# Kernel tuning notes

Hardware: AMD Instinct MI355X
Metric: run time of the kernel (lower is better)

Reference implementation:

```python
import math
import jax, jax.numpy as jnp
from jax import lax

D_MODEL = 1024
BATCH = 8
SEQ = 4096
DEPTH = 2

CTX_LEN = 256
GRID_W = 64
Q_BLOCK = 128
ROPE_BASE = 10000.0
EPS = 1e-6

GQA_HEADS = 8
GQA_KV_HEADS = 2
GQA_HEAD_DIM = 64
MLA_HEADS = 8
MLA_Q_RANK = 256
MLA_KV_RANK = 128
MLA_NOPE_DIM = 64
MLA_ROPE_DIM = 32
MLA_V_DIM = 64
ATTN_WIDTH = GQA_HEADS * GQA_HEAD_DIM + MLA_HEADS * MLA_V_DIM
ATTN_SPLITS = (GQA_HEADS * GQA_HEAD_DIM, GQA_KV_HEADS * GQA_HEAD_DIM, GQA_KV_HEADS * GQA_HEAD_DIM,
               MLA_Q_RANK, MLA_KV_RANK, MLA_ROPE_DIM, ATTN_WIDTH)
ATTN_IN = (GQA_HEADS + 2 * GQA_KV_HEADS) * GQA_HEAD_DIM + MLA_Q_RANK + MLA_KV_RANK + MLA_ROPE_DIM + ATTN_WIDTH
HY_WIDTH = D_MODEL
HY_ORDER = 2
HY_SHORT = 3
HY_BANDS = 16
HY_EMB = 1 + 2 * HY_BANDS
HY_FFN = 64
HY_FAST_DECAY = 0.3
HY_SLOW_DECAY = 1.5
HY_DECAY_TARGET = 1e-2


def _f32(a):
    return a.astype(jnp.float32)


def split_cols(p, sizes):
    out, start = [], 0
    for n in sizes:
        out.append(p[..., start:start + n])
        start += n
    return out


def rms_norm(x, w):
    xf = _f32(x)
    y = xf * lax.rsqrt(jnp.mean(xf * xf, axis=-1, keepdims=True) + EPS)
    return (y * _f32(w)).astype(x.dtype)


def modulate(x, norm_w, shift, scale):
    return rms_norm(x, norm_w) * (1 + scale) + shift


def axial_rope_tables(n_tokens, rot_dim):
    n_rows = n_tokens // GRID_W
    rows = jnp.repeat(jnp.arange(n_rows, dtype=jnp.int32), GRID_W)
    cols = jnp.tile(jnp.arange(GRID_W, dtype=jnp.int32), n_rows)
    quarter = rot_dim // 4
    inv_freq = ROPE_BASE ** (-jnp.arange(quarter, dtype=jnp.float32) / quarter)
    ang_r = _f32(rows)[:, None] * inv_freq
    ang_c = _f32(cols)[:, None] * inv_freq
    return (jnp.cos(ang_r), jnp.sin(ang_r), jnp.cos(ang_c), jnp.sin(ang_c))


def rotate_pairs(x, cos, sin):
    a, b = jnp.split(x, 2, axis=-1)
    return jnp.concatenate([a * cos - b * sin, b * cos + a * sin], axis=-1)


def apply_axial_rope(x, tables):
    cr, sr, cc, sc = (t[:, None, :].astype(x.dtype) for t in tables)
    xr, xc = jnp.split(x, 2, axis=-1)
    return jnp.concatenate([rotate_pairs(xr, cr, sr), rotate_pairs(xc, cc, sc)], axis=-1)


def block_attention(q, k, v, scale):
    B, Lq, Hkv, G, d = q.shape
    nb = Lq // Q_BLOCK
    kf, vf = _f32(k), _f32(v)
    qb = jnp.moveaxis(q.reshape(B, nb, Q_BLOCK, Hkv, G, d), 1, 0)

    def one_block(qi):
        s = jnp.einsum("bqhgd,bkhd->bhgqk", _f32(qi), kf) * scale
        p = jax.nn.softmax(s, axis=-1)
        return jnp.einsum("bhgqk,bkhe->bqhge", p, vf)

    o = lax.map(one_block, qb)
    return jnp.moveaxis(o, 0, 1).reshape(B, Lq, Hkv * G, v.shape[-1]).astype(v.dtype)


def attn_project(h, w_in, q_norm_w, k_norm_w, cq_norm_w, ckv_norm_w, w_uq, w_ukv, rope_a, rope_m):
    B, L, _ = h.shape
    q_a, k_a, v_a, c_q, c_kv, k_pe, gate = split_cols(h @ w_in, ATTN_SPLITS)
    q_a = rms_norm(q_a.reshape(B, L, GQA_HEADS, GQA_HEAD_DIM), q_norm_w)
    k_a = rms_norm(k_a.reshape(B, L, GQA_KV_HEADS, GQA_HEAD_DIM), k_norm_w)
    v_a = v_a.reshape(B, L, GQA_KV_HEADS, GQA_HEAD_DIM)
    q_m = (rms_norm(c_q, cq_norm_w) @ w_uq).reshape(B, L, MLA_HEADS, MLA_NOPE_DIM + MLA_ROPE_DIM)
    kv_m = (rms_norm(c_kv, ckv_norm_w) @ w_ukv).reshape(B, L, MLA_HEADS, MLA_NOPE_DIM + MLA_V_DIM)
    q_nope, q_pe = q_m[..., :MLA_NOPE_DIM], q_m[..., MLA_NOPE_DIM:]
    k_nope, v_m = kv_m[..., :MLA_NOPE_DIM], kv_m[..., MLA_NOPE_DIM:]
    k_pe = k_pe.reshape(B, L, 1, MLA_ROPE_DIM)
    if rope_a is not None:
        q_a = apply_axial_rope(q_a, rope_a)
        k_a = apply_axial_rope(k_a, rope_a)
        q_pe = apply_axial_rope(q_pe, rope_m)
        k_pe = apply_axial_rope(k_pe, rope_m)
    q_m = jnp.concatenate([q_nope, q_pe], axis=-1)
    k_m = jnp.concatenate([k_nope, jnp.broadcast_to(k_pe, (B, L, MLA_HEADS, MLA_ROPE_DIM))], axis=-1)
    return q_a, k_a, v_a, q_m, k_m, v_m, gate


def attn_mixer(h_lat, h_ctx, w_in, q_norm_w, k_norm_w, cq_norm_w, ckv_norm_w, w_uq, w_ukv, w_out, with_ctx_out):
    L = h_lat.shape[1]
    rope_a = axial_rope_tables(L, GQA_HEAD_DIM)
    rope_m = axial_rope_tables(L, MLA_ROPE_DIM)
    lq_a, lk_a, lv_a, lq_m, lk_m, lv_m, l_gate = attn_project(
        h_lat, w_in, q_norm_w, k_norm_w, cq_norm_w, ckv_norm_w, w_uq, w_ukv, rope_a, rope_m)
    cq_a, ck_a, cv_a, cq_m, ck_m, cv_m, c_gate = attn_project(
        h_ctx, w_in, q_norm_w, k_norm_w, cq_norm_w, ckv_norm_w, w_uq, w_ukv, None, None)

    def mix(q_a, q_m, gate, k_a, v_a, k_m, v_m):
        B, Lq = q_a.shape[:2]
        o_a = block_attention(q_a.reshape(B, Lq, GQA_KV_HEADS, GQA_HEADS // GQA_KV_HEADS, GQA_HEAD_DIM),
                              k_a, v_a, GQA_HEAD_DIM ** -0.5)
        o_m = block_attention(q_m[:, :, :, None, :], k_m, v_m, (MLA_NOPE_DIM + MLA_ROPE_DIM) ** -0.5)
        o = jnp.concatenate([o_a.reshape(B, Lq, -1), o_m.reshape(B, Lq, -1)], axis=-1)
        return (o * jax.nn.silu(gate)) @ w_out

    y_lat = mix(lq_a, lq_m, l_gate,
                jnp.concatenate([ck_a, lk_a], axis=1), jnp.concatenate([cv_a, lv_a], axis=1),
                jnp.concatenate([ck_m, lk_m], axis=1), jnp.concatenate([cv_m, lv_m], axis=1))
    y_ctx = mix(cq_a, cq_m, c_gate, ck_a, cv_a, ck_m, cv_m) if with_ctx_out else None
    return y_lat, y_ctx


def hyena_filters(L, w1, b1, w2, b2, w3, b3, freq):
    t = jnp.linspace(0.0, 1.0, L, dtype=jnp.float32)[:, None]
    w = (2.0 * math.pi / L) * jnp.arange(L, dtype=jnp.float32)[:, None]
    bands = jnp.linspace(1e-4, HY_BANDS - 1, HY_BANDS, dtype=jnp.float32)
    emb = jnp.concatenate([t, jnp.cos(w * bands), -jnp.sin(w * bands)], axis=-1)
    hid = jnp.sin(_f32(freq) * (emb @ _f32(w1) + _f32(b1)))
    hid = jnp.sin(_f32(freq) * (hid @ _f32(w2) + _f32(b2)))
    h = (hid @ _f32(w3) + _f32(b3)).reshape(L, HY_ORDER, 2, HY_WIDTH)
    max_decay = math.log(HY_DECAY_TARGET) / HY_FAST_DECAY
    min_decay = math.log(HY_DECAY_TARGET) / HY_SLOW_DECAY
    deltas = jnp.linspace(min_decay, max_decay, HY_WIDTH, dtype=jnp.float32)
    h = h * jnp.exp(-t * jnp.abs(deltas))[:, None, None, :]
    fwd, bwd = h[:, :, 0], h[:, :, 1]
    kern = jnp.concatenate([fwd, jnp.zeros((1, HY_ORDER, HY_WIDTH), jnp.float32), bwd[:0:-1]], axis=0)
    kern = kern / jnp.sum(jnp.abs(kern), axis=0, keepdims=True)
    return jnp.fft.rfft(kern, axis=0)


def long_conv(u, k_f, skip):
    L = u.shape[1]
    uf = _f32(u)
    y = jnp.fft.irfft(jnp.fft.rfft(uf, n=2 * L, axis=1) * k_f, n=2 * L, axis=1)[:, :L]
    return (y + uf * _f32(skip)).astype(u.dtype)


def short_conv(u, w, b):
    L = u.shape[1]
    pad = HY_SHORT // 2
    up = jnp.pad(u, ((0, 0), (pad, pad), (0, 0)))
    return sum(up[:, j:j + L] * w[j] for j in range(HY_SHORT)) + b


def hyena_mixer(h, w_in, conv_w, conv_b, f_w1, f_b1, f_w2, f_b2, f_w3, f_b3, freq, skip, w_out):
    L = h.shape[1]
    p = h @ w_in
    u = short_conv(p[..., :(HY_ORDER + 1) * HY_WIDTH], conv_w, conv_b)
    gate = p[..., (HY_ORDER + 1) * HY_WIDTH:]
    parts = jnp.split(u, HY_ORDER + 1, axis=-1)
    k_f = hyena_filters(L, f_w1, f_b1, f_w2, f_b2, f_w3, f_b3, freq)
    z = parts[0]
    for o in range(HY_ORDER):
        z = parts[o + 1] * long_conv(z, k_f[:, o], skip[o])
    return (z * jax.nn.silu(gate)) @ w_out


def setup_inputs(seed: int = 0) -> dict:
    key = jax.random.key(seed)
    ks = jax.random.split(key, 32)
    n_attn = (DEPTH + 1) // 2
    n_hy = DEPTH // 2
    f32 = jnp.float32

    def nrm(k, shape, fan_in):
        return jax.random.normal(k, shape, f32) * fan_in ** -0.5

    def gain(k, shape):
        return 1.0 + 0.05 * jax.random.normal(k, shape, f32)

    def small(k, shape, s=0.02):
        return s * jax.random.normal(k, shape, f32)

    return {
        "x": jax.random.normal(ks[0], (BATCH, SEQ, D_MODEL), f32),
        "c": jax.random.normal(ks[1], (BATCH, D_MODEL), f32),
        "ctx": jax.random.normal(ks[2], (BATCH, CTX_LEN, D_MODEL), f32),
        "c_ctx": jax.random.normal(ks[3], (D_MODEL,), f32),
        "ada_w": nrm(ks[4], (DEPTH, D_MODEL, 3 * D_MODEL), D_MODEL),
        "ada_b": small(ks[5], (DEPTH, 3 * D_MODEL)),
        "norm_w": gain(ks[6], (DEPTH, D_MODEL)),
        "attn_w_in": nrm(ks[7], (n_attn, D_MODEL, ATTN_IN), D_MODEL),
        "attn_q_norm": gain(ks[8], (n_attn, GQA_HEAD_DIM)),
        "attn_k_norm": gain(ks[9], (n_attn, GQA_HEAD_DIM)),
        "mla_q_norm": gain(ks[10], (n_attn, MLA_Q_RANK)),
        "mla_kv_norm": gain(ks[11], (n_attn, MLA_KV_RANK)),
        "mla_w_uq": nrm(ks[12], (n_attn, MLA_Q_RANK, MLA_HEADS * (MLA_NOPE_DIM + MLA_ROPE_DIM)), MLA_Q_RANK),
        "mla_w_ukv": nrm(ks[13], (n_attn, MLA_KV_RANK, MLA_HEADS * (MLA_NOPE_DIM + MLA_V_DIM)), MLA_KV_RANK),
        "attn_w_out": nrm(ks[14], (n_attn, ATTN_WIDTH, D_MODEL), ATTN_WIDTH),
        "hy_w_in": nrm(ks[15], (n_hy, D_MODEL, (HY_ORDER + 2) * HY_WIDTH), D_MODEL),
        "hy_conv_w": nrm(ks[16], (n_hy, HY_SHORT, (HY_ORDER + 1) * HY_WIDTH), HY_SHORT),
        "hy_conv_b": small(ks[17], (n_hy, (HY_ORDER + 1) * HY_WIDTH)),
        "hy_ffn_w1": nrm(ks[18], (n_hy, HY_EMB, HY_FFN), HY_EMB),
        "hy_ffn_b1": small(ks[19], (n_hy, HY_FFN), 0.1),
        "hy_ffn_w2": nrm(ks[20], (n_hy, HY_FFN, HY_FFN), HY_FFN),
        "hy_ffn_b2": small(ks[21], (n_hy, HY_FFN), 0.1),
        "hy_ffn_w3": nrm(ks[22], (n_hy, HY_FFN, HY_ORDER * 2 * HY_WIDTH), HY_FFN),
        "hy_ffn_b3": small(ks[23], (n_hy, HY_ORDER * 2 * HY_WIDTH), 0.1),
        "hy_freq": gain(ks[24], (n_hy, HY_FFN)),
        "hy_skip": small(ks[25], (n_hy, HY_ORDER, HY_WIDTH), 0.1),
        "hy_w_out": nrm(ks[26], (n_hy, HY_WIDTH, D_MODEL), HY_WIDTH),
        "final_norm_w": gain(ks[27], (D_MODEL,)),
    }


def reference(x, c, ctx, c_ctx, ada_w, ada_b, norm_w, attn_w_in, attn_q_norm, attn_k_norm,
              mla_q_norm, mla_kv_norm, mla_w_uq, mla_w_ukv, attn_w_out, hy_w_in, hy_conv_w, hy_conv_b,
              hy_ffn_w1, hy_ffn_b1, hy_ffn_w2, hy_ffn_b2, hy_ffn_w3, hy_ffn_b3, hy_freq, hy_skip,
              hy_w_out, final_norm_w):
    last_attn = (DEPTH - 1) - ((DEPTH - 1) % 2)
    s_lat = jax.nn.silu(c)
# ... rest of the reference not shown
```

## Files before the change

kernel.hip:

```cpp
#include <hip/hip_runtime.h>
#include <hip/hip_cooperative_groups.h>
#include <cstdio>
#include <cstdint>
namespace cg = cooperative_groups;

#ifndef MK_LAUNCHES
#define MK_LAUNCHES 1
#endif

#ifndef PROBE_REPEAT
#define PROBE_REPEAT -1
#endif
#ifndef DBG_SKIP
#define DBG_SKIP 0
#endif
#define DEV __device__ __forceinline__
typedef unsigned short bf16_t;
typedef short bf16x8 __attribute__((ext_vector_type(8)));
typedef short s16x4 __attribute__((ext_vector_type(4)));
typedef float f32x16 __attribute__((ext_vector_type(16)));
typedef float f32x4 __attribute__((ext_vector_type(4)));
typedef float f32x2 __attribute__((ext_vector_type(2)));
typedef unsigned u32x4 __attribute__((ext_vector_type(4)));
typedef unsigned u32x2 __attribute__((ext_vector_type(2)));
// ... 857 lines not shown
    const bf16_t* kbase = Kp + (size_t)b * LK * ldk + kcol; const bf16_t* vbase = Vp + (size_t)b * LK * ldv + vcol;
    constexpr bool K2 = (KCH * 64 > 512);
    const bool k2 = K2 && (tid + 512 < KCH * 64);
    const int kr0 = tid / KCH, kc0 = tid % KCH, kr1 = k2 ? (tid + 512) / KCH : kr0, kc1 = k2 ? (tid + 512) % KCH : kc0;
    const int vr = tid >> 3, vc = tid & 7;
    u32x4 skX0, skX1 = {0u, 0u, 0u, 0u}, svX;
#define A_LOADK(t, S) do { const int tt_ = (t) < NT ? (t) : NT - 1; const size_t kp_ = (size_t)tt_ * 64; sk##S##0 = *(const u32x4*)(kbase + (kp_ + kr0) * ldk + kc0 * 8); if (K2) sk##S##1 = *(const u32x4*)(kbase + (kp_ + kr1) * ldk + kc1 * 8); } while (0)
#define A_LOADV(t, S) do { const int tt_ = (t) < NT ? (t) : NT - 1; sv##S = *(const u32x4*)(vbase + ((size_t)tt_ * 64 + vr) * ldv + vc * 8); } while (0)
#define A_STOREK(slot, S) do { char* b_ = lds + (slot) * KB; *(u32x4*)(b_ + kr0 * KRS + kc0 * 16) = sk##S##0; if (K2) *(u32x4*)(b_ + kr1 * KRS + kc1 * 16) = sk##S##1; } while (0)
#define A_STOREV(slot, S) do { *(u32x4*)(lds + VOFF + (slot) * VB + vr * VRS + vc * 16) = sv##S; } while (0)
    f32x16 o0, o1, negm;
#pragma unroll
    for (int r = 0; r < 16; ++r) { o0[r] = 0.f; o1[r] = 0.f; negm[r] = 0.f; }
    asm volatile("" : "+v"(negm));
    float mhat = 0.f, l_run = 0.f;
    const int g1 = (lane >> 4) & 1, tq = (lane & 15) >> 2, tp = lane & 3;
    const int vt_off = VOFF + (4 * hi + tq) * VRS + (16 * g1 + 4 * tp) * 2;
    const int kf_off = l31 * KRS + hi * 16;
#define A_QK(P0, P1, slot) do { const char* kb_ = lds + (slot) * KB + kf_off; \
        _Pragma("unroll") for (int ks = 0; ks < NKS; ++ks) { \
            const bf16x8 ka = *(const bf16x8*)(kb_ + ks * 32); const bf16x8 kb2 = *(const bf16x8*)(kb_ + 32 * KRS + ks * 32); \
            if (ks == 0) { P0 = __builtin_amdgcn_mfma_f32_32x32x16_bf16(ka, qf[0], negm, 0, 0, 0); P1 = __builtin_amdgcn_mfma_f32_32x32x16_bf16(kb2, qf[0], negm, 0, 0, 0); } \
            else { P0 = __builtin_amdgcn_mfma_f32_32x32x16_bf16(ka, qf[ks], P0, 0, 0, 0); P1 = __builtin_amdgcn_mfma_f32_32x32x16_bf16(kb2, qf[ks], P1, 0, 0, 0); } } } while (0)
    A_LOADK(0, X); A_LOADV(0, X); A_STOREK(0, X); A_STOREV(0, X); A_LOADK(1, X); A_STOREK(1, X);
    __syncthreads();
    f32x16 pA0, pA1, pB0, pB1;
#pragma unroll
    for (int r = 0; r < 16; ++r) { pB0[r] = 0.f; pB1[r] = 0.f; }
    A_QK(pA0, pA1, 0);
#define A_STEP(P0, P1, N0, N1, t, SL, SS) do { \
        A_LOADK((t) + 2, SL); A_LOADV((t) + 1, SL); \
        __builtin_amdgcn_s_setprio(1); A_QK(N0, N1, ((t) + 1) & 1); __builtin_amdgcn_s_setprio(0); \
        float a_ = fmaxf(fmaxf(P0[0], P0[1]), P1[0]), c_ = fmaxf(fmaxf(P0[2], P0[3]), P1[1]); a_ = fmaxf(fmaxf(a_, P1[2]), P1[3]); \
        _Pragma("unroll") for (int r = 4; r < 16; r += 4) { a_ = fmaxf(fmaxf(a_, P0[r]), P0[r + 1]); c_ = fmaxf(fmaxf(c_, P0[r + 2]), P0[r + 3]); a_ = fmaxf(fmaxf(a_, P1[r]), P1[r + 1]); c_ = fmaxf(fmaxf(c_, P1[r + 2]), P1[r + 3]); } \
        const float rm = swapmax32(fmaxf(a_, c_)); \
        if ((t) == 0 || __any(rm > THR)) { \
            const float dl = ((t) == 0) ? rm : fmaxf(rm, 0.f); mhat += dl; \
            _Pragma("unroll") for (int r = 0; r < 16; ++r) { P0[r] -= dl; P1[r] -= dl; N0[r] -= dl; N1[r] -= dl; } \
            if ((t) != 0) { const float f = __builtin_amdgcn_exp2f(-dl); l_run *= f; _Pragma("unroll") for (int r = 0; r < 16; ++r) { o0[r] *= f; o1[r] *= f; } } \
            _Pragma("unroll") for (int r = 0; r < 16; ++r) negm[r] = -mhat; asm volatile("" : "+v"(negm)); } \
        float ls = 0.f; \
        _Pragma("unroll") for (int r = 0; r < 16; ++r) { P0[r] = __builtin_amdgcn_exp2f(P0[r]); P1[r] = __builtin_amdgcn_exp2f(P1[r]); ls += P0[r] + P1[r]; } \
        l_run += ls; \
        u32x4 pw[4]; \
        pw[0] = (u32x4){pk2(P0[0], P0[1]), pk2(P0[2], P0[3]), pk2(P0[4], P0[5]), pk2(P0[6], P0[7])}; \
        pw[1] = (u32x4){pk2(P0[8], P0[9]), pk2(P0[10], P0[11]), pk2(P0[12], P0[13]), pk2(P0[14], P0[15])}; \
        pw[2] = (u32x4){pk2(P1[0], P1[1]), pk2(P1[2], P1[3]), pk2(P1[4], P1[5]), pk2(P1[6], P1[7])}; \
        pw[3] = (u32x4){pk2(P1[8], P1[9]), pk2(P1[10], P1[11]), pk2(P1[12], P1[13]), pk2(P1[14], P1[15])}; \
        { const char* vb_ = lds + ((t) & 1) * VB + vt_off; \
        _Pragma("unroll") for (int s = 0; s < 4; ++s) { const bf16x8 pb = __builtin_bit_cast(bf16x8, pw[s]); \
            _Pragma("unroll") for (int dt = 0; dt < 2; ++dt) { const char* vp = vb_ + s * 16 * VRS + dt * 64; \
                const s16x4 lo = __builtin_bit_cast(s16x4, __builtin_amdgcn_ds_read_tr16_b64_v4i16((LAS s16x4*)vp)); \
                const s16x4 hh = __builtin_bit_cast(s16x4, __builtin_amdgcn_ds_read_tr16_b64_v4i16((LAS s16x4*)(vp + 8 * VRS))); \
                const bf16x8 vf = (bf16x8){lo[0], lo[1], lo[2], lo[3], hh[0], hh[1], hh[2], hh[3]}; \
                if (dt == 0) o0 = __builtin_amdgcn_mfma_f32_32x32x16_bf16(vf, pb, o0, 0, 0, 0); else o1 = __builtin_amdgcn_mfma_f32_32x32x16_bf16(vf, pb, o1, 0, 0, 0); } } } \
        A_STOREK((t) & 1, SS); A_STOREV(((t) + 1) & 1, SS); \
        __syncthreads(); } while (0)
    for (int t = 0; t < NT; t += 2) {
        A_STEP(pA0, pA1, pB0, pB1, t, X, X);
        A_STEP(pB0, pB1, pA0, pA1, t + 1, X, X);
    }
#undef A_STEP
#undef A_QK
#undef A_LOADK
#undef A_LOADV
#undef A_STOREK
#undef A_STOREV
    const float inv = 1.0f / swapsum32(l_run);
    const size_t tok = (size_t)(b * SEQ + q0 + wid * 32 + l31);
#pragma unroll
    for (int dt = 0; dt < 2; ++dt)
#pragma unroll
        for (int g = 0; g < 4; ++g) { const int d = 32 * dt + 8 * g + 4 * hi; const size_t off = tok * 1024 + ocol + d;
            const u32x2 gw = *(const u32x2*)(Gt + off);
            const f32x16& oo = dt ? o1 : o0;
            u32x2 w; w.x = pk2(oo[4 * g] * inv * lo_bf(gw.x), oo[4 * g + 1] * inv * hi_bf(gw.x)); w.y = pk2(oo[4 * g + 2] * inv * lo_bf(gw.y), oo[4 * g + 3] * inv * hi_bf(gw.y));
            *(u32x2*)(OG + off) = w; }
}

DEV void phase_attn(char* lds, const Params& p) {
    const bf16_t* QA = (const bf16_t*)(p.ws + WS_QA); const bf16_t* KA = (const bf16_t*)(p.ws + WS_KA); const bf16_t* VA = (const bf16_t*)(p.ws + WS_VA);
    const bf16_t* QM = (const bf16_t*)(p.ws + WS_QM); const bf16_t* KM = (const bf16_t*)(p.ws + WS2_KM); const bf16_t* VM = (const bf16_t*)(p.ws + WS2_VM);
    const bf16_t* G = (const bf16_t*)(p.ws + WS_G); bf16_t* OG = (bf16_t*)(p.ws + WS2_OG);
    for (int u = blockIdx.x; u < 2048; u += gridDim.x) {
        const int type = u >> 10, rem = u & 1023, b = rem >> 7, h = (rem >> 4) & 7, qb = rem & 15;
        if (type == 0) attn_unit2<64>(lds, QA, 512, h * 64, KA, 128, (h >> 2) * 64, VA, 128, (h >> 2) * 64, G, OG, h * 64, b, qb * 256);
        else attn_unit2<96>(lds, QM, 768, h * 96, KM, 768, h * 96, VM, 512, h * 64, G, OG, 512 + h * 64, b, qb * 256);
    }
}

constexpr int CV_PADL = 192, CV_ROW = 4488, CV_RS = CV_ROW * 2;
constexpr int CV_UB = 8 * CV_RS;
constexpr int CV_FS = 16416;
DEV void conv_load_filter(char* lds, const bf16_t* gr) {
    const int tid = TID();
#pragma unroll
    for (int rnd = 0; rnd < 2; ++rnd) {
        const int ch = tid + rnd * 512;
        const u32x4 a = *(const u32x4*)(gr + ch * 8);
        u32x4 bq = {0u, 0u, 0u, 0u}; if (ch + 1 < 1024) bq = *(const u32x4*)(gr + ch * 8 + 8);
        const unsigned w[8] = {a.x, a.y, a.z, a.w, bq.x, bq.y, bq.z, bq.w};
        char* f = lds + CV_UB + ch * 16;
        *(u32x4*)(f) = a;
        u32x4 c1, c2, c3;
        c1.x = __builtin_amdgcn_alignbit(w[1], w[0], 16); c1.y = __builtin_amdgcn_alignbit(w[2], w[1], 16); c1.z = __builtin_amdgcn_alignbit(w[3], w[2], 16); c1.w = __builtin_amdgcn_alignbit(w[4], w[3], 16);
        c2 = (u32x4){w[1], w[2], w[3], w[4]};
        c3.x = __builtin_amdgcn_alignbit(w[2], w[1], 16); c3.y = __builtin_amdgcn_alignbit(w[3], w[2], 16); c3.z = __builtin_amdgcn_alignbit(w[4], w[3], 16); c3.w = __builtin_amdgcn_alignbit(w[5], w[4], 16);
        *(u32x4*)(f + CV_FS) = c1; *(u32x4*)(f + 2 * CV_FS) = c2; *(u32x4*)(f + 3 * CV_FS) = c3;
    }
}
DEV void sconv4(const bf16_t* px, int t, float w0, float w1, float w2, float bias, float* u) {
    const u32x2 mid = *(const u32x2*)(px + t);
    const float pm = (t > 0) ? bf2f(px[t - 1]) : 0.f, pp = (t + 4 < SEQ) ? bf2f(px[t + 4]) : 0.f;
    const float q0 = lo_bf(mid.x), q1 = hi_bf(mid.x), q2 = lo_bf(mid.y), q3 = hi_bf(mid.y);
    u[0] = w0 * pm + w1 * q0 + w2 * q1 + bias; u[1] = w0 * q0 + w1 * q1 + w2 * q2 + bias; u[2] = w0 * q1 + w1 * q2 + w2 * q3 + bias; u[3] = w0 * q2 + w1 * q3 + w2 * pp + bias;
}
template <bool V0, bool V1>
DEV void conv_step(const char* lds, f32x16 (&acc)[2][2], const int (&a_off)[2], const int (&b_off)[2], int d) {
    bf16x8 fa[2][4];
#pragma unroll
    for (int mt = 0; mt < 2; ++mt)
#pragma unroll
        for (int ks = 0; ks < 4; ++ks) { const char* ap = lds + a_off[mt] - 128 * d + ks * 32;
            const u32x2 lo = *(const u32x2*)ap, hh = *(const u32x2*)(ap + 8);
            fa[mt][ks] = __builtin_bit_cast(bf16x8, (u32x4){lo.x, lo.y, hh.x, hh.y}); }
#pragma unroll
    for (int n = 0; n < 2; ++n) {
        if ((n == 0 && V0) || (n == 1 && V1)) {
#pragma unroll
            for (int ks = 0; ks < 4; ++ks) { const bf16x8 fb = *(const bf16x8*)(lds + b_off[n] - 128 * d + ks * 32);
#pragma unroll
                for (int mt = 0; mt < 2; ++mt) acc[n][mt] = __builtin_amdgcn_mfma_f32_32x32x16_bf16(fa[mt][ks], fb, acc[n][mt], 0, 0, 0); }
        }
    }
}
struct ConvFrags { bf16x8 a[6], b0[4], b1[4]; };
DEV void conv_load_frags(ConvFrags& F, const char* lds, int a_off0, int a_off0h, int b_off0, int b_off1, int d) {
#pragma unroll
    for (int j = 0; j < 6; ++j) { const u32x2 lo = *(const u32x2*)(lds + a_off0 - 128 * d + (j - 2) * 32), hh = *(const u32x2*)(lds + a_off0h - 128 * d + (j - 2) * 32);
        F.a[j] = __builtin_bit_cast(bf16x8, (u32x4){lo.x, lo.y, hh.x, hh.y}); }
#pragma unroll
    for (int ks = 0; ks < 4; ++ks) { F.b0[ks] = *(const bf16x8*)(lds + b_off0 - 128 * d + ks * 32); F.b1[ks] = *(const bf16x8*)(lds + b_off1 - 128 * d + ks * 32); }
}
DEV void conv_mfma_frags(const ConvFrags& F, f32x16 (&acc)[2][2]) {
#pragma unroll
    for (int ks = 0; ks < 4; ++ks) {
        acc[0][0] = __builtin_amdgcn_mfma_f32_32x32x16_bf16(F.a[ks + 2], F.b0[ks], acc[0][0], 0, 0, 0);
        acc[0][1] = __builtin_amdgcn_mfma_f32_32x32x16_bf16(F.a[ks], F.b0[ks], acc[0][1], 0, 0, 0);
        acc[1][0] = __builtin_amdgcn_mfma_f32_32x32x16_bf16(F.a[ks + 2], F.b1[ks], acc[1][0], 0, 0, 0);
        acc[1][1] = __builtin_amdgcn_mfma_f32_32x32x16_bf16(F.a[ks], F.b1[ks], acc[1][1], 0, 0, 0);
    }
}
DEV void conv_mfma_loop(const char* lds, f32x16 (&acc)[2][2], int wid, int lane) {
    const int l31 = lane & 31, hi = lane >> 5;
#pragma unroll
    for (int a = 0; a < 2; ++a)
#pragma unroll
        for (int b = 0; b < 2; ++b)
#pragma unroll
            for (int r = 0; r < 16; ++r) acc[a][b][r] = 0.f;
    int a_off[2];
#pragma unroll
    for (int mt = 0; mt < 2; ++mt) { const int r = l31 + 32 * mt, q = (4 - (r & 3)) & 3; a_off[mt] = CV_UB + q * CV_FS + (4096 - r - q + 8 * hi) * 2; }
    int b_off[2];
#pragma unroll
    for (int n = 0; n < 2; ++n) { const int nt = 2 * wid + n; b_off[n] = (l31 & 7) * CV_RS + (CV_PADL + 64 * (4 * nt + (l31 >> 3)) + 8 * hi) * 2; }
    const int dlo = 8 * wid - 63;
// ... 199 lines not shown
    { const int i3 = tid & 255, h = tid >> 8; float sn, cs; sincospif(-(float)i3 * (1.0f / 4096.0f), &sn, &cs); const cf w1 = cf{cs, sn}; const cf w2 = cmul(w1, w1);
        cf t = h ? w1 : cf{1.f, 0.f};
#pragma unroll
        for (int sx = 0; sx < 16; ++sx) { T.t3[sx] = t; t = cmul(t, w2); } }
}
DEV void fft_pass23(char* A, char* B, const char* tw2, int tid, const FftTw& T) {
    asm volatile("" : "+v"(tid));
    cf v[16];
    {
        const int i = tid, k = i & 15;
        { const char* rb = A + ffp(i);
#pragma unroll
        for (int r = 0; r < 16; ++r) v[r] = *(const cf*)(rb + 4352 * r); }
#pragma unroll
        for (int r = 1; r < 16; ++r) v[r] = cmul(v[r], *(const cf*)(tw2 + k * 120 + (r - 1) * 8));
        dft16(v);
        const int j = ((i >> 4) << 8) + k;
        { char* wb = B + (j + 16 * (i >> 4)) * 8;
#pragma unroll
        for (int r = 0; r < 16; ++r) *(cf*)(wb + 136 * r) = v[FFT_BR4(r)]; }
        __syncthreads();
    }
    {
        const int i3 = tid & 255, h = tid >> 8;
        const char* rb3 = B + ffp(i3) + 2176 * h;
#pragma unroll
        for (int sx = 0; sx < 16; ++sx) v[sx] = *(const cf*)(rb3 + 4352 * sx);
#pragma unroll
        for (int sx = 0; sx < 16; ++sx) v[sx] = cmul(v[sx], T.t3[sx]);
        dft16(v);
        if (h) {
            const float c32[16] = {1.f, 0.98078528040323043f, 0.92387953251128674f, 0.83146961230254524f, 0.70710678118654752f, 0.55557023301960218f, 0.38268343236508977f, 0.19509032201612825f,
                                   0.f, -0.19509032201612825f, -0.38268343236508977f, -0.55557023301960218f, -0.70710678118654752f, -0.83146961230254524f, -0.92387953251128674f, -0.98078528040323043f};
            const float s32[16] = {0.f, -0.19509032201612825f, -0.38268343236508977f, -0.55557023301960218f, -0.70710678118654752f, -0.83146961230254524f, -0.92387953251128674f, -0.98078528040323043f,
                                   -1.f, -0.98078528040323043f, -0.92387953251128674f, -0.83146961230254524f, -0.70710678118654752f, -0.55557023301960218f, -0.38268343236508977f, -0.19509032201612825f};
#pragma unroll
            for (int m = 0; m < 16; ++m) { const cf x = v[FFT_BR4(m)]; v[FFT_BR4(m)] = cf{x.x * c32[m] - x.y * s32[m], x.x * s32[m] + x.y * c32[m]}; }
        }
        { char* wb3 = A + ffp(i3) + 34816 * h;
#pragma unroll
        for (int m = 0; m < 16; ++m) *(cf*)(wb3 + 2176 * m) = v[FFT_BR4(m)]; }
        __syncthreads();
    }
}
DEV void fft_pass1_store(char* D, cf (&v)[16], int tid) {
    dft16(v);
    { char* wb = D + 136 * tid;
#pragma unroll
    for (int r = 0; r < 16; ++r) *(cf*)(wb + 8 * r) = v[FFT_BR4(r)]; }
    __syncthreads();
}
constexpr size_t WS_CVIN = WS_H1;
DEV void fftconv_unit(char* lds, const Params& p, int c, const FftTw& T) {
    int tid = TID(); asm volatile("" : "+v"(tid));
    char* D0 = lds; char* D1 = lds + FF_BUF;
    const bf16_t* PT = (const bf16_t*)(p.ws + WS_PT); const bf16_t* GR = (const bf16_t*)(p.ws + WS_GR); const float* ssum = (const float*)(p.ws + WS_SSUM);
    bf16_t* OG2 = (bf16_t*)(p.ws + WS_OG2); float* IN = (float*)(p.ws + WS_CVIN) + (size_t)blockIdx.x * (8 * 4096);
    { const float w0 = p.conv_w[c], w1 = p.conv_w[3072 + c], w2 = p.conv_w[6144 + c], bias = p.conv_b[c];
#pragma unroll 2
        for (int k = 0; k < 8; ++k) { const int i = tid + k * 512, b = i >> 9, n0 = (i & 511) * 8;
            const bf16_t* px = PT + ((size_t)(b * 4096 + c)) * 4096;
            float q[10]; { const u32x4 m = *(const u32x4*)(px + n0); unpack8(m, q + 1); q[0] = (n0 > 0) ? bf2f(px[n0 - 1]) : 0.f; q[9] = (n0 + 8 < SEQ) ? bf2f(px[n0 + 8]) : 0.f; }
            f32x4 o0, o1;
#pragma unroll
            for (int e = 0; e < 4; ++e) { o0[e] = w0 * q[e] + w1 * q[e + 1] + w2 * q[e + 2] + bias; o1[e] = w0 * q[e + 4] + w1 * q[e + 5] + w2 * q[e + 6] + bias; }
            *(f32x4*)(IN + b * 4096 + n0) = o0; *(f32x4*)(IN + b * 4096 + n0 + 4) = o1; } }
    __syncthreads();
#pragma unroll 1
    for (int o = 0; o < 2; ++o) {
        cf KS[16];
        asm volatile("" : "+v"(tid));
        { const bf16_t* g = GR + (size_t)(o * 1024 + c) * 8192; const float invs = 1.0f / ssum[o * 1024 + c];
            cf v[16];
#pragma unroll
            for (int r = 0; r < 16; ++r) { const int n = tid + 512 * r; v[r] = cf{bf2f(g[(12288 - n) & 8191]) * invs, 0.f}; }
            fft_pass1_store(D0, v, tid);
            fft_pass23(D0, D1, lds + FF_T2, tid, T);
#pragma unroll
            for (int q = 0; q < 8; ++q) { const cf a = *(const cf*)(D0 + ffp(tid) + 4352 * q), b = *(const cf*)(D0 + ffp(tid) + 4352 * q + 34816); KS[q] = cadd(a, b); KS[q + 8] = csub(a, b); }
            __syncthreads(); }
        const float sk = p.skip[o * 1024 + c];
        const int part = (o == 0) ? 1024 : 2048;
        const float w0 = p.conv_w[part + c], w1 = p.conv_w[3072 + part + c], w2 = p.conv_w[6144 + part + c], bias = p.conv_b[part + c];
#pragma unroll 1
        for (int pr = 0; pr < 4; ++pr) {
            asm volatile("" : "+v"(tid));
            const float* ina = IN + (2 * pr) * 4096; const float* inb = ina + 4096;
            {
                cf v[16];
#pragma unroll
                for (int r = 0; r < 8; ++r) v[r] = cf{ina[tid + 512 * r], inb[tid + 512 * r]};
#pragma unroll
                for (int r = 8; r < 16; ++r) v[r] = cf{0.f, 0.f};
                fft_pass1_store(D0, v, tid);
                fft_pass23(D0, D1, lds + FF_T2, tid, T);
            }
            {
                cf v[16];
#pragma unroll
                for (int q = 0; q < 8; ++q) { const cf a = *(const cf*)(D0 + ffp(tid) + 4352 * q), b = *(const cf*)(D0 + ffp(tid) + 4352 * q + 34816);
                    const cf x0 = cmul(cadd(a, b), KS[q]), x1 = cmul(csub(a, b), KS[q + 8]);
                    v[q] = cf{x0.x, -x0.y}; v[q + 8] = cf{x1.x, -x1.y}; }
                fft_pass1_store(D1, v, tid);
                fft_pass23(D1, D0, lds + FF_T2, tid, T);
            }
            {
                const int n0 = 8 * tid; float ya[8], yb[8];
#pragma unroll
                for (int e = 0; e < 8; ++e) { const cf a = *(const cf*)(D1 + 64 * tid + 8 * (tid >> 1) + 8 * e), b = *(const cf*)(D1 + 64 * tid + 8 * (tid >> 1) + 8 * e + 34816); ya[e] = (a.x + b.x) * (1.0f / 8192.0f); yb[e] = -(a.y + b.y) * (1.0f / 8192.0f); }
#pragma unroll
                for (int hb = 0; hb < 2; ++hb) { const int b = 2 * pr + hb; float* inp = IN + b * 4096 + n0; const float* yy = hb ? yb : ya;
                    const bf16_t* px = PT + ((size_t)(b * 4096 + part + c)) * 4096;
                    float q[10]; { const u32x4 m = *(const u32x4*)(px + n0); unpack8(m, q + 1); q[0] = (n0 > 0) ? bf2f(px[n0 - 1]) : 0.f; q[9] = (n0 + 8 < SEQ) ? bf2f(px[n0 + 8]) : 0.f; }
                    const f32x4 u0 = *(const f32x4*)inp, u1 = *(const f32x4*)(inp + 4); const float uu[8] = {u0.x, u0.y, u0.z, u0.w, u1.x, u1.y, u1.z, u1.w};
                    float z[8];
#pragma unroll
                    for (int e = 0; e < 8; ++e) { const float xc = w0 * q[e] + w1 * q[e + 1] + w2 * q[e + 2] + bias; z[e] = xc * (yy[e] + sk * uu[e]); }
                    if (o == 0) { *(f32x4*)inp = (f32x4){z[0], z[1], z[2], z[3]}; *(f32x4*)(inp + 4) = (f32x4){z[4], z[5], z[6], z[7]}; }
                    else { float gg[8]; unpack8(*(const u32x4*)(PT + ((size_t)(b * 4096 + 3072 + c)) * 4096 + n0), gg);
#pragma unroll
                        for (int e = 0; e < 8; ++e) z[e] *= silu(gg[e]);
                        *(u32x4*)(OG2 + ((size_t)(b * 1024 + c)) * 4096 + n0) = pack8(z); } }
            }
        }
        __syncthreads();
    }
}

#define XB_TMO      128
#define XB_XCNT(j)  (256  + 64 * (j))
#define XB_XSUB(j)  (1280 + 64 * (j))
#define XB_XGEN(j)  (2304 + 64 * (j))
#define XB_TOP      3328
#define XB_TOPGEN   3392
#define XCD_BAR_WORDS 3456
#define XB_SPIN_CAP (1u << 20)
DEV unsigned xb_ld(unsigned* p) { return __hip_atomic_load(p, __ATOMIC_RELAXED, __HIP_MEMORY_SCOPE_AGENT); }
DEV unsigned xb_add(unsigned* p, unsigned v) { return __hip_atomic_fetch_add(p, v, __ATOMIC_RELAXED, __HIP_MEMORY_SCOPE_AGENT); }
DEV unsigned xb_xcc_id() { return (unsigned)__builtin_amdgcn_s_getreg((3 << 11) | 20) & 0xFu; }
#define XB_SPIN(cond, bar) do { unsigned _sp = 0; while (cond) { __builtin_amdgcn_s_sleep(1); \
    if ((++_sp & 255u) == 0u) { if (xb_ld(&(bar)[XB_TMO])) break; if (_sp > XB_SPIN_CAP) { atomicAdd(&(bar)[XB_TMO], 1u); break; } } } } while (0)
struct XcdBarrier { unsigned* bar; unsigned x; volatile LAS unsigned* st; };
DEV XcdBarrier xcd_barrier_post(unsigned* bar, volatile LAS unsigned* st) {
    XcdBarrier b; b.bar = bar; b.x = xb_xcc_id(); b.st = st;
    if (TID() == 0) (void)xb_add(&bar[XB_XCNT(b.x)], 1u);
    return b;
}
DEV void xcd_barrier_complete(unsigned* bar, unsigned x, unsigned& nloc, unsigned& nx) {
    const unsigned G = gridDim.x * gridDim.y * gridDim.z;
    unsigned sum, cnt, mine, sp = 0u;
    for (;;) {
        sum = 0u; cnt = 0u; mine = 0u;
#pragma unroll
        for (unsigned j = 0; j < 16; ++j) { const unsigned c = xb_ld(&bar[XB_XCNT(j)]); sum += c; cnt += (c > 0u) ? 1u : 0u; mine = (j == x) ? c : mine; }
        if (sum == G) break;
        __builtin_amdgcn_s_sleep(1);
        if ((++sp & 255u) == 0u) { if (xb_ld(&bar[XB_TMO])) break; if (sp > XB_SPIN_CAP) { atomicAdd(&bar[XB_TMO], 1u); break; } }
    }
    nloc = mine > 0u ? mine : 1u; nx = cnt > 0u ? cnt : 1u;
}
DEV void xcd_barrier(const XcdBarrier& b) {
    asm volatile("s_waitcnt vmcnt(0)" ::: "memory");
    __syncthreads();
    if (TID() == 0) {
        unsigned* bar = b.bar;
        __builtin_amdgcn_s_waitcnt(0);
        unsigned nloc = b.st[0], nx = b.st[1];
        if (nloc == 0u) { xcd_barrier_complete(bar, b.x, nloc, nx); b.st[0] = nloc; b.st[1] = nx; }
        const unsigned old = xb_add(&bar[XB_XSUB(b.x)], 1u);
        const unsigned gen = old / nloc;
        if (old + 1u == (gen + 1u) * nloc) {
            __builtin_amdgcn_fence(__ATOMIC_RELEASE, "agent");
            asm volatile("s_waitcnt vmcnt(0)" ::: "memory");
            const unsigned og = xb_add(&bar[XB_TOP], 1u);
            const unsigned tg = og / nx;
            if (og + 1u == (tg + 1u) * nx) xb_add(&bar[XB_TOPGEN], 1u);
            else XB_SPIN(xb_ld(&bar[XB_TOPGEN]) == tg, bar);
            __builtin_amdgcn_fence(__ATOMIC_ACQUIRE, "agent");
            xb_add(&bar[XB_XGEN(b.x)], 1u);
            asm volatile("s_waitcnt vmcnt(0)" ::: "memory");
        } else {
            XB_SPIN(xb_ld(&bar[XB_XGEN(b.x)]) == gen, bar);
            __builtin_amdgcn_fence(__ATOMIC_ACQUIRE, "agent");
            asm volatile("s_waitcnt vmcnt(0)" ::: "memory");
        }
    }
    __syncthreads();
}

constexpr int NPHASE = 12;
__global__ void __launch_bounds__(512) fwd_kernel(Params p) {
    char* lds = lds_dyn;
    char* ws = p.ws;
    volatile LAS unsigned* bst = (volatile LAS unsigned*)(LAS char*)(lds + LDS_BYTES - 64);
    { const int t0 = threadIdx.x;
        if (t0 < 16) bst[t0] = 0u;
        if ((t0 & 63) == 0) *(volatile LAS int*)(LAS char*)(lds + LDS_WTAB + 4 * hw_slot()) = t0 >> 6; }
    __syncthreads();
    if (MK_LAUNCHES == 1) (void)xcd_barrier_post((unsigned*)(ws + WS_CTL), bst);
    if (MK_LAUNCHES == 1 && p.ph_hi > NPHASE) cg::this_grid().sync();
#define SEAM(k) do { if (MK_LAUNCHES == 1 && (k) + 1 < p.ph_hi) { XcdBarrier xb_; xb_.bar = (unsigned*)(p.ws + WS_CTL); xb_.x = xb_xcc_id(); xb_.st = (volatile LAS unsigned*)(LAS char*)(lds + LDS_BYTES - 64); xcd_barrier(xb_); } } while (0)
#ifndef PHASE_MASK
// ... 83 lines not shown
```

Measured before the change: 2.288 ms.

## Prefetch Hyena epilogue operands across FFT passes and remap attention units per XCD

In the Hyena FFT convolution loop, the epilogue operands are now loaded into registers before the forward and inverse FFT passes instead of after them. These are the short-conv input, halo values, skip input and gate. The next pair's FFT input is also fetched while the current pair is processed, so global-load latency overlaps with LDS-bound FFT work. Separately, attention work units are permuted by blockIdx modulo 8, so blocks on the same XCD take contiguous units, which should improve L2 reuse of K/V. The prefetch adds many live VGPRs, which risks spills or lower occupancy.

After: 2.245 ms. About the same (-1.9%).

```diff
diff --git a/kernel.hip b/kernel.hip
--- a/kernel.hip
+++ b/kernel.hip
@@ -963,7 +963,8 @@
     const bf16_t* QA = (const bf16_t*)(p.ws + WS_QA); const bf16_t* KA = (const bf16_t*)(p.ws + WS_KA); const bf16_t* VA = (const bf16_t*)(p.ws + WS_VA);
     const bf16_t* QM = (const bf16_t*)(p.ws + WS_QM); const bf16_t* KM = (const bf16_t*)(p.ws + WS2_KM); const bf16_t* VM = (const bf16_t*)(p.ws + WS2_VM);
     const bf16_t* G = (const bf16_t*)(p.ws + WS_G); bf16_t* OG = (bf16_t*)(p.ws + WS2_OG);
-    for (int u = blockIdx.x; u < 2048; u += gridDim.x) {
+    const int vblk = (gridDim.x % 8 == 0) ? (int)((blockIdx.x % 8) * (gridDim.x / 8) + blockIdx.x / 8) : (int)blockIdx.x;
+    for (int u = vblk; u < 2048; u += gridDim.x) {
         const int type = u >> 10, rem = u & 1023, b = rem >> 7, h = (rem >> 4) & 7, qb = rem & 15;
         if (type == 0) attn_unit2<64>(lds, QA, 512, h * 64, KA, 128, (h >> 2) * 64, VA, 128, (h >> 2) * 64, G, OG, h * 64, b, qb * 256);
         else attn_unit2<96>(lds, QM, 768, h * 96, KM, 768, h * 96, VM, 512, h * 64, G, OG, 512 + h * 64, b, qb * 256);
@@ -1329,18 +1330,34 @@
         const float sk = p.skip[o * 1024 + c];
         const int part = (o == 0) ? 1024 : 2048;
         const float w0 = p.conv_w[part + c], w1 = p.conv_w[3072 + part + c], w2 = p.conv_w[6144 + part + c], bias = p.conv_b[part + c];
+        cf vin[8];
+#pragma unroll
+        for (int r = 0; r < 8; ++r) vin[r] = cf{IN[tid + 512 * r], IN[4096 + tid + 512 * r]};
 #pragma unroll 1
         for (int pr = 0; pr < 4; ++pr) {
             asm volatile("" : "+v"(tid));
-            const float* ina = IN + (2 * pr) * 4096; const float* inb = ina + 4096;
+            const int n0 = 8 * tid;
+            u32x4 eraw[2], egate[2]; f32x4 eu[2][2]; unsigned ehalo[2];
+#pragma unroll
+            for (int hb = 0; hb < 2; ++hb) { const int b = 2 * pr + hb; const bf16_t* px = PT + ((size_t)(b * 4096 + part + c)) * 4096;
+                eraw[hb] = *(const u32x4*)(px + n0);
+                const unsigned ha = px[n0 - 1], hz = px[n0 + 8];
+                ehalo[hb] = ((n0 > 0) ? ha : 0u) | (((n0 + 8 < SEQ) ? hz : 0u) << 16);
+                eu[hb][0] = *(const f32x4*)(IN + b * 4096 + n0); eu[hb][1] = *(const f32x4*)(IN + b * 4096 + n0 + 4);
+                egate[hb] = (o == 1) ? *(const u32x4*)(PT + ((size_t)(b * 4096 + 3072 + c)) * 4096 + n0) : (u32x4){0u, 0u, 0u, 0u}; }
             {
                 cf v[16];
 #pragma unroll
-                for (int r = 0; r < 8; ++r) v[r] = cf{ina[tid + 512 * r], inb[tid + 512 * r]};
+                for (int r = 0; r < 8; ++r) v[r] = vin[r];
 #pragma unroll
                 for (int r = 8; r < 16; ++r) v[r] = cf{0.f, 0.f};
                 fft_pass1_store(D0, v, tid);
                 fft_pass23(D0, D1, lds + FF_T2, tid, T);
+            }
+            {
+                const int pn = (pr < 3) ? pr + 1 : pr; const float* ina = IN + (2 * pn) * 4096;
+#pragma unroll
+                for (int r = 0; r < 8; ++r) vin[r] = cf{ina[tid + 512 * r], ina[4096 + tid + 512 * r]};
             }
             {
                 cf v[16];
@@ -1352,19 +1369,18 @@
                 fft_pass23(D1, D0, lds + FF_T2, tid, T);
             }
             {
-                const int n0 = 8 * tid; float ya[8], yb[8];
+                float ya[8], yb[8];
 #pragma unroll
                 for (int e = 0; e < 8; ++e) { const cf a = *(const cf*)(D1 + 64 * tid + 8 * (tid >> 1) + 8 * e), b = *(const cf*)(D1 + 64 * tid + 8 * (tid >> 1) + 8 * e + 34816); ya[e] = (a.x + b.x) * (1.0f / 8192.0f); yb[e] = -(a.y + b.y) * (1.0f / 8192.0f); }
 #pragma unroll
                 for (int hb = 0; hb < 2; ++hb) { const int b = 2 * pr + hb; float* inp = IN + b * 4096 + n0; const float* yy = hb ? yb : ya;
-                    const bf16_t* px = PT + ((size_t)(b * 4096 + part + c)) * 4096;
-                    float q[10]; { const u32x4 m = *(const u32x4*)(px + n0); unpack8(m, q + 1); q[0] = (n0 > 0) ? bf2f(px[n0 - 1]) : 0.f; q[9] = (n0 + 8 < SEQ) ? bf2f(px[n0 + 8]) : 0.f; }
-                    const f32x4 u0 = *(const f32x4*)inp, u1 = *(const f32x4*)(inp + 4); const float uu[8] = {u0.x, u0.y, u0.z, u0.w, u1.x, u1.y, u1.z, u1.w};
+                    float q[10]; unpack8(eraw[hb], q + 1); q[0] = lo_bf(ehalo[hb]); q[9] = hi_bf(ehalo[hb]);
+                    const f32x4 u0 = eu[hb][0], u1 = eu[hb][1]; const float uu[8] = {u0.x, u0.y, u0.z, u0.w, u1.x, u1.y, u1.z, u1.w};
                     float z[8];
 #pragma unroll
                     for (int e = 0; e < 8; ++e) { const float xc = w0 * q[e] + w1 * q[e + 1] + w2 * q[e + 2] + bias; z[e] = xc * (yy[e] + sk * uu[e]); }
                     if (o == 0) { *(f32x4*)inp = (f32x4){z[0], z[1], z[2], z[3]}; *(f32x4*)(inp + 4) = (f32x4){z[4], z[5], z[6], z[7]}; }
-                    else { float gg[8]; unpack8(*(const u32x4*)(PT + ((size_t)(b * 4096 + 3072 + c)) * 4096 + n0), gg);
+                    else { float gg[8]; unpack8(egate[hb], gg);
 #pragma unroll
                         for (int e = 0; e < 8; ++e) z[e] *= silu(gg[e]);
                         *(u32x4*)(OG2 + ((size_t)(b * 1024 + c)) * 4096 + n0) = pack8(z); } }
```
